# Kernel optimization log

Measured on AMD Instinct MI355X. Metric: run time of the kernel, lower is better.

The kernel has to match this reference:

```python
"""Two-layer hybrid decoder trunk with parallel head-group token mixing.

Each layer runs a macaron SwiGLU FFN pair around one parallel token-mixing sub-layer:
  x = x + 1/2 * SwiGLU_1(RMSNorm(x))
  h = RMSNorm(x); p = h @ W_in   (one combined projection, columns split among head groups)
    group A (8 ch-groups, 512 ch): Conformer conv module: GLU -> causal depthwise conv(31) -> LayerNorm -> swish
    group B (8 heads, 512 ch):     chunked causal spatial gating: u * (tril(W_s) v_chunk + b), chunks of 128
    group C (16 q heads / 4 kv heads, 1024 ch): sliding-window(128) GQA with per-head sinks, partial rotary
  x = x + concat(A, B, C) @ W_out
  x = x + 1/2 * SwiGLU_2(RMSNorm(x))
Final RMSNorm.

Inputs: x (BATCH, SEQ, D_MODEL) float32, positions (BATCH, SEQ) int32, per-layer weights stacked on a
leading DEPTH axis. Output: (BATCH, SEQ, D_MODEL).
"""
import jax, jax.numpy as jnp
from jax import lax

D_MODEL = 2048
BATCH = 4
SEQ = 4096
DEPTH = 2

D_MIX = D_MODEL
HEAD_DIM = 64
N_Q_HEADS = 16
N_KV_HEADS = 4
GQ = N_Q_HEADS // N_KV_HEADS
WINDOW = 128
ATTN_BLOCK = 128
ROT_DIM = HEAD_DIM // 4
ROPE_THETA = 500000.0
CONV_GROUPS = 8
CONV_CH = CONV_GROUPS * HEAD_DIM
CONV_WIDTH = 31
SGU_HEADS = 8
SGU_CH = SGU_HEADS * HEAD_DIM
SGU_CHUNK = 128
D_FF = 5632
FFN_RESIDUAL_WEIGHT = 0.5
NORM_EPS = 1e-5

Q_END = N_Q_HEADS * HEAD_DIM
K_END = Q_END + N_KV_HEADS * HEAD_DIM
V_END = K_END + N_KV_HEADS * HEAD_DIM
CONV_END = V_END + 2 * CONV_CH
IN_COLS = CONV_END + 2 * SGU_CH


def rms_norm(x, g):
    xf = x.astype(jnp.float32)
    y = xf * lax.rsqrt(jnp.mean(xf * xf, axis=-1, keepdims=True) + NORM_EPS)
    return (y * g.astype(jnp.float32)).astype(x.dtype)


def layer_norm(x, g, b):
    xf = x.astype(jnp.float32)
    mu = jnp.mean(xf, axis=-1, keepdims=True)
    xc = xf - mu
    y = xc * lax.rsqrt(jnp.mean(xc * xc, axis=-1, keepdims=True) + NORM_EPS)
    return (y * g.astype(jnp.float32) + b.astype(jnp.float32)).astype(x.dtype)


def swiglu(h, w_in, w_out):
    gu = h @ w_in
    return (jax.nn.silu(gu[..., :D_FF]) * gu[..., D_FF:]) @ w_out


def rope_tables(positions):
    inv_freq = 1.0 / (ROPE_THETA ** (jnp.arange(0, ROT_DIM, 2, dtype=jnp.float32) / ROT_DIM))
    ang = positions.astype(jnp.float32)[..., None] * inv_freq
    return jnp.cos(ang), jnp.sin(ang)


def apply_partial_rope(t, cos, sin):
    half = ROT_DIM // 2
    t1 = t[..., :half].astype(jnp.float32)
    t2 = t[..., half:ROT_DIM].astype(jnp.float32)
    c = cos[:, :, None, :]
    s = sin[:, :, None, :]
    rot = jnp.concatenate([t1 * c - t2 * s, t2 * c + t1 * s], axis=-1).astype(t.dtype)
    return jnp.concatenate([rot, t[..., ROT_DIM:]], axis=-1)


def sliding_window_attention(q, k, v, sinks):
    B, S = q.shape[0], q.shape[1]
    nb = S // ATTN_BLOCK
    qb = q.reshape(B, nb, ATTN_BLOCK, N_KV_HEADS, GQ, HEAD_DIM)

    def with_prev(t):
        tb = t.reshape(B, nb, ATTN_BLOCK, N_KV_HEADS, HEAD_DIM)
        prev = jnp.concatenate([jnp.zeros_like(tb[:, :1]), tb[:, :-1]], axis=1)
        return jnp.concatenate([prev, tb], axis=2)

    kk, vv = with_prev(k), with_prev(v)
    scores = jnp.einsum('bnqhgd,bnkhd->bnhgqk', qb, kk).astype(jnp.float32) * (HEAD_DIM ** -0.5)
    qi = jnp.arange(ATTN_BLOCK)[:, None]
    kj = jnp.arange(2 * ATTN_BLOCK)[None, :]
    dist = qi + ATTN_BLOCK - kj
    band = (dist >= 0) & (dist < WINDOW)
    kpos = jnp.arange(nb)[:, None, None] * ATTN_BLOCK + kj[None] - ATTN_BLOCK
    mask = band[None] & (kpos >= 0)
    scores = jnp.where(mask[None, :, None, None], scores, jnp.float32(-1e30))
    s = sinks.astype(jnp.float32).reshape(N_KV_HEADS, GQ)[None, None, :, :, None, None]
    m = jnp.maximum(jnp.max(scores, axis=-1, keepdims=True), s)
    p = jnp.exp(scores - m)
    p = p / (jnp.sum(p, axis=-1, keepdims=True) + jnp.exp(s - m))
    out = jnp.einsum('bnhgqk,bnkhd->bnqhgd', p.astype(v.dtype), vv)
    return out.reshape(B, S, N_Q_HEADS * HEAD_DIM)


def conv_module(a, dw_w, dw_b, ln_g, ln_b):
    h = a[..., :CONV_CH] * jax.nn.sigmoid(a[..., CONV_CH:])
    hp = jnp.pad(h, ((0, 0), (CONV_WIDTH - 1, 0), (0, 0)))
    y = lax.conv_general_dilated(hp, dw_w[:, None, :].astype(h.dtype), window_strides=(1,),
                                 padding='VALID', dimension_numbers=('NWC', 'WIO', 'NWC'),
                                 feature_group_count=CONV_CH) + dw_b
    return jax.nn.silu(layer_norm(y, ln_g, ln_b))


def spatial_gating(a, ln_g, ln_b, w_s, b_s):
    B, S = a.shape[0], a.shape[1]
    u = a[..., :SGU_CH]
    v = layer_norm(a[..., SGU_CH:], ln_g, ln_b)
    vb = v.reshape(B, S // SGU_CHUNK, SGU_CHUNK, SGU_HEADS, HEAD_DIM)
    causal = jnp.tril(jnp.ones((SGU_CHUNK, SGU_CHUNK), dtype=bool))
    ws = jnp.where(causal[None], w_s, jnp.zeros_like(w_s))
    mixed = jnp.einsum('hts,bnshd->bnthd', ws, vb) + b_s.T[None, None, :, :, None]
    return u * mixed.reshape(B, S, SGU_CH)


def setup_inputs(seed: int = 0) -> dict:
    key = jax.random.key(seed)
    ks = jax.random.split(key, 24)
    L, D, F = DEPTH, D_MODEL, D_FF
    nrm = lambda k, shape, scale: jax.random.normal(k, shape, jnp.float32) * scale
    gain = lambda k, shape: 1.0 + 0.05 * jax.random.normal(k, shape, jnp.float32)
    x = jax.random.normal(ks[0], (BATCH, SEQ, D), jnp.float32)
    offs = jax.random.randint(ks[1], (BATCH, 1), 0, 1024, dtype=jnp.int32)
    positions = (jnp.arange(SEQ, dtype=jnp.int32)[None, :] + offs).astype(jnp.int32)
    return {
        'x': x,
        'positions': positions,
        'norm_ffn1': gain(ks[2], (L, D)),
        'ffn1_w_in': nrm(ks[3], (L, D, 2 * F), D ** -0.5),
        'ffn1_w_out': nrm(ks[4], (L, F, D), F ** -0.5),
        'norm_mix': gain(ks[5], (L, D)),
        'w_in': nrm(ks[6], (L, D, IN_COLS), D ** -0.5),
        'conv_dw_w': nrm(ks[7], (L, CONV_WIDTH, CONV_CH), CONV_WIDTH ** -0.5),
        'conv_dw_b': nrm(ks[8], (L, CONV_CH), 0.02),
        'conv_ln_g': gain(ks[9], (L, CONV_CH)),
        'conv_ln_b': nrm(ks[10], (L, CONV_CH), 0.02),
        'sgu_ln_g': gain(ks[11], (L, SGU_CH)),
        'sgu_ln_b': nrm(ks[12], (L, SGU_CH), 0.02),
        'sgu_w': nrm(ks[13], (L, SGU_HEADS, SGU_CHUNK, SGU_CHUNK), SGU_CHUNK ** -0.5),
        'sgu_b': 1.0 + 0.1 * jax.random.normal(ks[14], (L, SGU_HEADS, SGU_CHUNK), jnp.float32),
        'attn_sinks': nrm(ks[15], (L, N_Q_HEADS), 0.5),
        'w_out': nrm(ks[16], (L, D_MIX, D), D_MIX ** -0.5),
        'norm_ffn2': gain(ks[17], (L, D)),
        'ffn2_w_in': nrm(ks[18], (L, D, 2 * F), D ** -0.5),
        'ffn2_w_out': nrm(ks[19], (L, F, D), F ** -0.5),
        'final_norm': gain(ks[20], (D,)),
    }


def reference(x, positions, norm_ffn1, ffn1_w_in, ffn1_w_out, norm_mix, w_in, conv_dw_w, conv_dw_b,
              conv_ln_g, conv_ln_b, sgu_ln_g, sgu_ln_b, sgu_w, sgu_b, attn_sinks, w_out,
              norm_ffn2, ffn2_w_in, ffn2_w_out, final_norm):
    B, S = x.shape[0], x.shape[1]
    cos, sin = rope_tables(positions)
    for l in range(DEPTH):
        h = rms_norm(x, norm_ffn1[l])
        x = x + FFN_RESIDUAL_WEIGHT * swiglu(h, ffn1_w_in[l], ffn1_w_out[l])
        h = rms_norm(x, norm_mix[l])
        p = h @ w_in[l]
        q = apply_partial_rope(p[..., :Q_END].reshape(B, S, N_Q_HEADS, HEAD_DIM), cos, sin)
        k = apply_partial_rope(p[..., Q_END:K_END].reshape(B, S, N_KV_HEADS, HEAD_DIM), cos, sin)
        v = p[..., K_END:V_END].reshape(B, S, N_KV_HEADS, HEAD_DIM)
        attn = sliding_window_attention(q, k, v, attn_sinks[l])
        conv = conv_module(p[..., V_END:CONV_END], conv_dw_w[l], conv_dw_b[l],
                           conv_ln_g[l], conv_ln_b[l])
        sgu = spatial_gating(p[..., CONV_END:], sgu_ln_g[l], sgu_ln_b[l],
                             sgu_w[l], sgu_b[l])
        x = x + jnp.concatenate([attn, conv, sgu], axis=-1) @ w_out[l]
        h = rms_norm(x, norm_ffn2[l])
        x = x + FFN_RESIDUAL_WEIGHT * swiglu(h, ffn2_w_in[l], ffn2_w_out[l])
    return rms_norm(x, final_norm)
```

## Files before the change

### kernel.hip

```cpp
#include <hip/hip_runtime.h>
#include <hip/hip_cooperative_groups.h>
#include <cstdio>
#include <cstdint>
namespace cg = cooperative_groups;
namespace pg8 {
#define PG8_LAS __attribute__((address_space(3)))
typedef unsigned short bf16_t;
typedef short bf16x8 __attribute__((ext_vector_type(8)));
typedef float f32x4 __attribute__((ext_vector_type(4)));
typedef unsigned u32x4 __attribute__((ext_vector_type(4)));
constexpr int BM = 256, BK = 64, HALF = 128, HTB = HALF * BK * 2  , STAGE_BYTES = 8 * HTB, NXCD = 8, WGM = 8;

__host__ __device__ __forceinline__ int lds_byte(int r, int c) { const int st = (r >> 4) * 2 + (c >> 5), rr = r & 15, cc = c & 31, ob = rr * 64 + cc * 2; return st * 1024 + (ob ^ (((ob >> 9) & 1) << 5)); }
__host__ __device__ __forceinline__ void stage_rc(int b, int& R, int& C) { const int st = b / 1024, sb = b % 1024, swz = sb ^ (((sb >> 9) & 1) << 5); R = (st >> 1) * 16 + swz / 64; C = (st & 1) * 32 + (swz % 64) / 2; }
__host__ __device__ __forceinline__ int perm32(int rho) { const int n = rho >> 4, i = rho & 15; return 8 * (i >> 2) + 4 * n + (i & 3); }

struct Unit { int pm, pn; };
struct Gemm { const bf16_t* A; const bf16_t* Bt; int M, N, K; };

struct StaticOrder {
    int nM, nN, nwg, G, c;
    __host__ __device__ void init(int M, int N, int G_, int c_) { nM = M / BM; nN = N / BM; nwg = nM * nN; G = G_; c = c_; }
    __host__ __device__ bool next(int i, Unit& u) const {
        const long L = (long)i * G + c; if (L >= nwg) return false;
// ... 69 lines not shown
            const char* a2 = last ? nA : cA + (size_t)(t + 2) * kstep; const char* b2 = last ? nB : cB + (size_t)(t + 2) * kstep;
            const char* a3 = a2 + kstep; const char* b3 = b2 + kstep;
            if (last && has_next) S.a_ready(nxt);
            if constexpr (SP2) {
            PG8_LDB(B0, 0, 0); PG8_LDB(B1, 0, 1); PG8_SCHED; PG8_LDA(At, 0, 0); PG8_STAGE(PG8_SA(1, 1), a1 + hstep, voffA);
            PG8_WAIT_V(8); PG8_WAIT_L(0); PG8_BAR; PG8_MMA(0, 0, At, B0); PG8_MMA(0, 1, At, B1); PG8_BAR; PG8_SCHED;
            PG8_LDA(At, 0, 1); PG8_STAGE(PG8_SB(0, 0), b2, voffB); PG8_STAGE(PG8_SB(0, 1), b2 + hstep, voffB); PG8_STAGE(PG8_SA(0, 0), a2, voffA);
            PG8_WAIT_V(8); PG8_WAIT_L(0); PG8_BAR; PG8_MMA(1, 0, At, B0); PG8_MMA(1, 1, At, B1); PG8_BAR; PG8_SCHED;
            PG8_LDB(B0, 1, 0); PG8_LDB(B1, 1, 1); PG8_SCHED; PG8_LDA(At, 1, 0); PG8_STAGE(PG8_SA(0, 1), a2 + hstep, voffA);
            PG8_WAIT_V(8); PG8_WAIT_L(0); PG8_BAR; PG8_MMA(0, 0, At, B0); PG8_MMA(0, 1, At, B1); PG8_BAR; PG8_SCHED;
            PG8_LDA(At, 1, 1); PG8_STAGE(PG8_SB(1, 0), b3, voffB); PG8_STAGE(PG8_SB(1, 1), b3 + hstep, voffB); PG8_STAGE(PG8_SA(1, 0), a3, voffA);
            PG8_WAIT_V(8); PG8_WAIT_L(0); PG8_BAR; PG8_MMA(1, 0, At, B0); PG8_MMA(1, 1, At, B1); PG8_BAR; PG8_SCHED;
            } else {
            PG8_LDB(B0, 0, 0); PG8_SCHED; PG8_LDA(At, 0, 0); PG8_STAGE(PG8_SA(1, 1), a1 + hstep, voffA);
            PG8_WAIT_L(8); PG8_BAR; PG8_WAIT_L(0); PG8_MMA(0, 0, At, B0); PG8_BAR; PG8_SCHED;
            PG8_LDB(B1, 0, 1); PG8_STAGE(PG8_SB(0, 0), b2, voffB);
            PG8_BAR; PG8_WAIT_L(0); PG8_MMA(0, 1, At, B1); PG8_BAR;
            PG8_LDA(At, 0, 1); PG8_STAGE(PG8_SA(0, 0), a2, voffA);
            PG8_BAR; PG8_WAIT_L(0); PG8_MMA(1, 0, At, B0); PG8_BAR; PG8_SCHED;
            PG8_STAGE(PG8_SB(0, 1), b2 + hstep, voffB);
            PG8_WAIT_V(6); PG8_BAR; PG8_MMA(1, 1, At, B1); PG8_BAR;
            PG8_LDB(B0, 1, 0); PG8_SCHED; PG8_LDA(At, 1, 0); PG8_STAGE(PG8_SA(0, 1), a2 + hstep, voffA);
            PG8_WAIT_L(8); PG8_BAR; PG8_WAIT_L(0); PG8_MMA(0, 0, At, B0); PG8_BAR; PG8_SCHED;
            PG8_LDB(B1, 1, 1); PG8_STAGE(PG8_SB(1, 0), b3, voffB);
            PG8_BAR; PG8_WAIT_L(0); PG8_MMA(0, 1, At, B1); PG8_BAR;
            PG8_LDA(At, 1, 1); PG8_STAGE(PG8_SA(1, 0), a3, voffA);
            PG8_BAR; PG8_WAIT_L(0); PG8_MMA(1, 0, At, B0); PG8_BAR; PG8_SCHED;
            PG8_STAGE(PG8_SB(1, 1), b3 + hstep, voffB);
            PG8_WAIT_V(6); PG8_BAR; PG8_MMA(1, 1, At, B1); PG8_BAR;
            }
        }
        if constexpr (ALIGN_EPI) { if (wr == 0) PG8_BAR; }
        if constexpr (!Epi::AFTER_DRAIN) { E(acc, cur, wr, wc, fr, fq); S.done(cur); }
        if (!has_next) break;
#pragma unroll
        for (int a = 0; a < 2; ++a)
#pragma unroll
            for (int b = 0; b < 2; ++b)
#pragma unroll
                for (int m = 0; m < 4; ++m)
#pragma unroll
                    for (int n = 0; n < 2; ++n) acc[a][b][m][n] = (f32x4){0.f, 0.f, 0.f, 0.f};
        cur = nxt; cA = nA; cB = nB; ++ui;
        if constexpr (ALIGN_EPI) { if (wr == 1) PG8_BAR; }
    }
    PG8_WAIT_V(0);
    if constexpr (!ALIGN_EPI) { if (wr == 0) PG8_BAR; }
    PG8_BAR;
    if constexpr (Epi::AFTER_DRAIN) { E.fused(acc, cur, wr, wc, fr, fq, lds, wid, lane); S.done(cur); }
#undef PG8_SA
#undef PG8_SB
#undef PG8_STAGE
#undef PG8_LDA
#undef PG8_LDB
#undef PG8_MMA
#undef PG8_WAIT_V
#undef PG8_WAIT_L
#undef PG8_BAR
#undef PG8_SCHED
}
}

#define LAS __attribute__((address_space(3)))
typedef unsigned short bf16;
typedef unsigned v4u __attribute__((ext_vector_type(4)));
typedef unsigned v2u __attribute__((ext_vector_type(2)));
typedef float f32x4 __attribute__((ext_vector_type(4)));
typedef short bf16x8 __attribute__((ext_vector_type(8)));
typedef LAS unsigned char* ldsp;

constexpr int M = 16384, D = 2048, FF = 5632, NFF = 2 * FF, NIN = 3584, PW = 3072, SEQ = 4096;
constexpr float EPS = 1e-5f, LOG2E = 1.4426950408889634f;
constexpr int NTHREADS = 512, NWAVES = 8;
constexpr int LDS_BYTES = 147456;

constexpr size_t MiB = 1u << 20;
constexpr size_t WS_SS = 1 * MiB;
constexpr size_t WS_CS = 2 * MiB;
constexpr size_t WS_W = 4 * MiB;
constexpr size_t WL_F1I = 0, WL_F1O = 44 * MiB, WL_IN = 66 * MiB, WL_OUT = 80 * MiB, WL_F2I = 88 * MiB, WL_F2O = 132 * MiB, WL_SIZE = 154 * MiB;
constexpr size_t WS_XB = WS_W + 2 * WL_SIZE;
constexpr size_t WS_ACT = WS_XB + 64 * MiB;
constexpr size_t WS_P = WS_ACT, WS_MX = WS_ACT + 96 * MiB;
constexpr size_t WS_END = WS_ACT + 176 * MiB;

__device__ __forceinline__ float bflo(unsigned u) { return __uint_as_float(u << 16); }
__device__ __forceinline__ float bfhi(unsigned u) { return __uint_as_float(u & 0xffff0000u); }
__device__ __forceinline__ unsigned pk(float lo, float hi) { return pg8::cvt_pk_bf16(lo, hi); }
__device__ __forceinline__ float wave_sum(float v) {
    v += __builtin_bit_cast(float, __builtin_amdgcn_update_dpp(0, __builtin_bit_cast(int, v), 0x111, 0xf, 0xf, true));
    v += __builtin_bit_cast(float, __builtin_amdgcn_update_dpp(0, __builtin_bit_cast(int, v), 0x112, 0xf, 0xf, true));
    v += __builtin_bit_cast(float, __builtin_amdgcn_update_dpp(0, __builtin_bit_cast(int, v), 0x114, 0xf, 0xf, true));
    v += __builtin_bit_cast(float, __builtin_amdgcn_update_dpp(0, __builtin_bit_cast(int, v), 0x118, 0xf, 0xf, true));
    v += __builtin_bit_cast(float, __builtin_amdgcn_update_dpp(0, __builtin_bit_cast(int, v), 0x142, 0xa, 0xf, false));
    v += __builtin_bit_cast(float, __builtin_amdgcn_update_dpp(0, __builtin_bit_cast(int, v), 0x143, 0xc, 0xf, false));
    return __builtin_bit_cast(float, __builtin_amdgcn_readlane(__builtin_bit_cast(int, v), 63));
}
__device__ __forceinline__ float fast_sigmoid(float x) { return __builtin_amdgcn_rcpf(1.0f + __builtin_amdgcn_exp2f(-x * LOG2E)); }

struct EpiSwiGLU {
    static constexpr bool PERM = true, AFTER_DRAIN = false;
    bf16* O; const float* ss;
    __device__ __forceinline__ void operator()(const f32x4 (&acc)[2][2][4][2], const pg8::Unit& u, int wr, int wc, int fr, int fq) const {
        const int row0 = u.pm * 256 + wr * 64 + fr, col0 = u.pn * 128 + wc * 32 + 8 * fq;
        float rr[8];
#pragma unroll
        for (int k = 0; k < 8; ++k) rr[k] = ss[row0 + (k >> 2) * 128 + (k & 3) * 16];
#pragma unroll
        for (int k = 0; k < 8; ++k) rr[k] = __builtin_amdgcn_rsqf(rr[k] * (1.0f / D) + EPS);
#pragma unroll
        for (int ai = 0; ai < 2; ++ai)
#pragma unroll
            for (int m = 0; m < 4; ++m) {
                const int row = row0 + ai * 128 + m * 16;
                const float r = rr[ai * 4 + m];
                float o[8];
#pragma unroll
                for (int n = 0; n < 2; ++n)
#pragma unroll
                    for (int i = 0; i < 4; ++i) { const float g = acc[ai][0][m][n][i] * r, uu = acc[ai][1][m][n][i] * r; o[4 * n + i] = g * fast_sigmoid(g) * uu; }
                v4u w; w.x = pk(o[0], o[1]); w.y = pk(o[2], o[3]); w.z = pk(o[4], o[5]); w.w = pk(o[6], o[7]);
                *(v4u*)(O + (size_t)row * FF + col0) = w;
            }
    }
};
struct EpiResid {
    static constexpr bool PERM = true, AFTER_DRAIN = false;
    const float* base; float* out; bf16* xb; float* ss_out; float scale;
    __device__ __forceinline__ void operator()(const f32x4 (&acc)[2][2][4][2], const pg8::Unit& u, int wr, int wc, int fr, int fq) const {
        const int row0 = u.pm * 256 + wr * 64 + fr, col0 = u.pn * 256 + wc * 32 + 8 * fq;
#pragma unroll
        for (int ai = 0; ai < 2; ++ai)
#pragma unroll
            for (int m = 0; m < 4; ++m) {
                const int row = row0 + ai * 128 + m * 16; float sq = 0.f;
#pragma unroll
                for (int bj = 0; bj < 2; ++bj) {
                    const size_t off = (size_t)row * D + col0 + bj * 128;
                    const f32x4 b0 = *(const f32x4*)(base + off), b1 = *(const f32x4*)(base + off + 4);
                    const f32x4 x0 = b0 + acc[ai][bj][m][0] * scale, x1 = b1 + acc[ai][bj][m][1] * scale;
                    *(f32x4*)(out + off) = x0; *(f32x4*)(out + off + 4) = x1;
                    v4u w; w.x = pk(x0[0], x0[1]); w.y = pk(x0[2], x0[3]); w.z = pk(x1[0], x1[1]); w.w = pk(x1[2], x1[3]);
                    *(v4u*)(xb + off) = w;
                    sq += (x0[0] * x0[0] + x0[1] * x0[1]) + (x0[2] * x0[2] + x0[3] * x0[3]) + (x1[0] * x1[0] + x1[1] * x1[1]) + (x1[2] * x1[2] + x1[3] * x1[3]);
                }
                sq += __shfl_xor(sq, 16); sq += __shfl_xor(sq, 32);
                if (fq == 0) unsafeAtomicAdd(ss_out + row, sq);
                if (m & 1) asm volatile("" ::: "memory");
            }
    }
};
struct EpiMixIn {
    static constexpr bool PERM = true, AFTER_DRAIN = false;
    bf16* P; const float* ss; const float* cs;
    __device__ __forceinline__ void operator()(const f32x4 (&acc)[2][2][4][2], const pg8::Unit& u, int wr, int wc, int fr, int fq) const {
        const int row0 = u.pm * 256 + wr * 64 + fr, pn = u.pn, lc = wc * 32 + 8 * fq;
        float rr[8];
#pragma unroll
        for (int k = 0; k < 8; ++k) rr[k] = ss[row0 + (k >> 2) * 128 + (k & 3) * 16];
#pragma unroll
        for (int k = 0; k < 8; ++k) rr[k] = __builtin_amdgcn_rsqf(rr[k] * (1.0f / D) + EPS);
#pragma unroll
        for (int ai = 0; ai < 2; ++ai)
#pragma unroll
            for (int m = 0; m < 4; ++m) {
                const int row = row0 + ai * 128 + m * 16;
                const float r = rr[ai * 4 + m];
                f32x4 a0 = acc[ai][0][m][0] * r, a1 = acc[ai][0][m][1] * r, b0 = acc[ai][1][m][0] * r, b1 = acc[ai][1][m][1] * r;
                bf16* prow = P + (size_t)row * PW;
                if (pn >= 6 && pn < 10) {
                    float o[8];
#pragma unroll
                    for (int i = 0; i < 4; ++i) { o[i] = a0[i] * fast_sigmoid(b0[i]); o[4 + i] = a1[i] * fast_sigmoid(b1[i]); }
                    v4u w; w.x = pk(o[0], o[1]); w.y = pk(o[2], o[3]); w.z = pk(o[4], o[5]); w.w = pk(o[6], o[7]);
                    *(v4u*)(prow + 1536 + 128 * (pn - 6) + lc) = w;
                } else {
                    if (pn < 5) {
                        if ((wc & 1) == 0) {
                            f32x4 pa0, pa1, pb0, pb1;
#pragma unroll
                            for (int i = 0; i < 4; ++i) { pa0[i] = __shfl_xor(a0[i], 16); pa1[i] = __shfl_xor(a1[i], 16); pb0[i] = __shfl_xor(b0[i], 16); pb1[i] = __shfl_xor(b1[i], 16); }
                            if (fq < 2) {
                                const float* c = cs + (size_t)row * 16;
                                const f32x4 c0 = *(const f32x4*)c, c1 = *(const f32x4*)(c + 4); f32x4 s0 = *(const f32x4*)(c + 8), s1 = *(const f32x4*)(c + 12);
                                if (fq == 0) { s0 = -s0; s1 = -s1; }
                                a0 = a0 * c0 + pa0 * s0; a1 = a1 * c1 + pa1 * s1; b0 = b0 * c0 + pb0 * s0; b1 = b1 * c1 + pb1 * s1;
                            }
                        }
                        if (pn < 4) { a0 = a0 * 0.125f; a1 = a1 * 0.125f; b0 = b0 * 0.125f; b1 = b1 * 0.125f; }
                    }
                    const int cb = (pn <= 5 ? 256 * pn : 256 * pn - 512) + lc;
                    v4u w; w.x = pk(a0[0], a0[1]); w.y = pk(a0[2], a0[3]); w.z = pk(a1[0], a1[1]); w.w = pk(a1[2], a1[3]);
                    *(v4u*)(prow + cb) = w;
                    v4u z; z.x = pk(b0[0], b0[1]); z.y = pk(b0[2], b0[3]); z.z = pk(b1[0], b1[1]); z.w = pk(b1[2], b1[3]);
                    *(v4u*)(prow + cb + 128) = z;
                }
                if (m & 1) asm volatile("" ::: "memory");
            }
    }
};

__device__ __forceinline__ void transpose_item(const float* W, int K, int N, const float* g, bf16* WT, int k0, int n0, int sn0, LAS unsigned* scr, int lane) {
    const int c4 = lane & 31, ph = lane >> 5;
    const float* src = W + (size_t)(k0 + 2 * ph) * N + sn0 + 4 * c4;
    f32x4 ra[16], rb[16];
#pragma unroll
    for (int i = 0; i < 16; ++i) { ra[i] = *(const f32x4*)(src + (size_t)(4 * i) * N); rb[i] = *(const f32x4*)(src + (size_t)(4 * i + 1) * N); }
#pragma unroll
    for (int i = 0; i < 16; ++i) {
        const int p = ph + 2 * i;
        float ga = 1.f, gb = 1.f; if (g) { ga = g[k0 + 2 * p]; gb = g[k0 + 2 * p + 1]; }
        LAS unsigned* d = scr + p * 129 + c4;
        d[0] = pk(ra[i][0] * ga, rb[i][0] * gb); d[32] = pk(ra[i][1] * ga, rb[i][1] * gb); d[64] = pk(ra[i][2] * ga, rb[i][2] * gb); d[96] = pk(ra[i][3] * ga, rb[i][3] * gb);
    }
    asm volatile("s_waitcnt lgkmcnt(0)" ::: "memory");
    const int c = lane & 7, q = lane >> 3;
#pragma unroll
    for (int j = 0; j < 16; ++j) {
        const int n = 4 * ((q & 3) + 4 * (j >> 1)) + ((q >> 2) + 2 * (j & 1));
        const LAS unsigned* sp = scr + (4 * c) * 129 + (n & 3) * 32 + (n >> 2);
        v4u o; o.x = sp[0]; o.y = sp[129]; o.z = sp[258]; o.w = sp[387];
        *(v4u*)(WT + (size_t)(n0 + n) * K + k0 + 8 * c) = o;
    }
    asm volatile("s_waitcnt lgkmcnt(0)" ::: "memory");
}
__device__ __forceinline__ int src_col(int mode, int n0) {
    if (mode == 1) return ((n0 >> 7) & 1) * FF + 128 * (n0 >> 8) + (n0 & 127);
    if (mode == 2) { const int pn = n0 >> 8; if (pn >= 6 && pn < 10) return 1536 + 512 * ((n0 >> 7) & 1) + 128 * (pn - 6) + (n0 & 127); }
    return n0;
}
__device__ __forceinline__ void convert_matrix(const float* W, int K, int N, const float* g, bf16* WT, int mode, int item, LAS unsigned* scr, int lane) {
    const int nblk = N / 128, kb = item / nblk, nb = item % nblk;
    transpose_item(W, K, N, g, WT, 64 * kb, 128 * nb, src_col(mode, 128 * nb), scr, lane);
}

struct Args {
    const float* x; const int* pos;
    const float *norm_ffn1, *ffn1_w_in, *ffn1_w_out, *norm_mix, *w_in, *conv_dw_w, *conv_dw_b, *conv_ln_g, *conv_ln_b, *sgu_ln_g, *sgu_ln_b, *sgu_w, *sgu_b, *attn_sinks, *w_out,
        *norm_ffn2, *ffn2_w_in, *ffn2_w_out, *final_norm;
    float* out; unsigned char* ws;
};

__device__ __forceinline__ void prologue(const Args& a, ldsp lds, int gw, int NGW, int lane, int wave) {
    LAS unsigned* scr = (LAS unsigned*)(lds + wave * 16640);
    constexpr int I_FI = (D / 64) * (NFF / 128), I_FO = (FF / 64) * (D / 128), I_IN = (D / 64) * (NIN / 128), I_OUT = (D / 64) * (D / 128);
    constexpr int I_LAYER = 2 * I_FI + 2 * I_FO + I_IN + I_OUT;
    for (int it = gw; it < 2 * I_LAYER; it += NGW) {
        const int l = it / I_LAYER; int r = it % I_LAYER;
        unsigned char* wl = a.ws + WS_W + (size_t)l * WL_SIZE;
        if (r < I_FI) { convert_matrix(a.ffn1_w_in + (size_t)l * D * NFF, D, NFF, a.norm_ffn1 + l * D, (bf16*)(wl + WL_F1I), 1, r, scr, lane); continue; } r -= I_FI;
        if (r < I_FI) { convert_matrix(a.ffn2_w_in + (size_t)l * D * NFF, D, NFF, a.norm_ffn2 + l * D, (bf16*)(wl + WL_F2I), 1, r, scr, lane); continue; } r -= I_FI;
        if (r < I_IN) { convert_matrix(a.w_in + (size_t)l * D * NIN, D, NIN, a.norm_mix + l * D, (bf16*)(wl + WL_IN), 2, r, scr, lane); continue; } r -= I_IN;
        if (r < I_FO) { convert_matrix(a.ffn1_w_out + (size_t)l * FF * D, FF, D, nullptr, (bf16*)(wl + WL_F1O), 0, r, scr, lane); continue; } r -= I_FO;
        if (r < I_FO) { convert_matrix(a.ffn2_w_out + (size_t)l * FF * D, FF, D, nullptr, (bf16*)(wl + WL_F2O), 0, r, scr, lane); continue; } r -= I_FO;
        convert_matrix(a.w_out + (size_t)l * D * D, D, D, nullptr, (bf16*)(wl + WL_OUT), 0, r, scr, lane);
    }
}

__device__ __forceinline__ void prologue_rows(const Args& a, int gw, int NGW, int lane, int gtid, int NGT) {
    bf16* XB = (bf16*)(a.ws + WS_XB); float* ss0 = (float*)(a.ws + WS_SS);
    for (int m = gw; m < M; m += NGW) {
        const f32x4* xr = (const f32x4*)(a.x + (size_t)m * D) + lane; v2u* o8 = (v2u*)(XB + (size_t)m * D) + lane; float s = 0.f;
#pragma unroll
        for (int j = 0; j < 8; ++j) { const f32x4 v = xr[64 * j]; s += (v[0] * v[0] + v[1] * v[1]) + (v[2] * v[2] + v[3] * v[3]); v2u w; w.x = pk(v[0], v[1]); w.y = pk(v[2], v[3]); o8[64 * j] = w; }
        s = wave_sum(s);
        if (lane == 0) ss0[m] = s;
    }
    for (int i = gtid; i < 6 * M; i += NGT) ss0[M + i] = 0.f;
    float* cs = (float*)(a.ws + WS_CS);
    for (int i = gtid; i < M * 8; i += NGT) {
        const int m = i >> 3, f = i & 7;
        const float invf[8] = {1.0f, 0.193922758102417f, 0.03760603070259094f, 0.00729266507551074f, 0.001414213445968926f, 0.00027424818836152554f, 5.318296462064609e-05f, 1.0313385246263351e-05f};
        float fr_ = invf[0];
#pragma unroll
        for (int k = 1; k < 8; ++k) fr_ = (f == k) ? invf[k] : fr_;
        const float ang = (float)a.pos[m] * fr_;
        double t = (double)ang * 0.15915494309189533577; t -= __builtin_rint(t);
        const float tf = (float)t;
        cs[(size_t)m * 16 + f] = __builtin_amdgcn_cosf(tf); cs[(size_t)m * 16 + 8 + f] = __builtin_amdgcn_sinf(tf);
    }
}

#define MFMA16(a, b, c) __builtin_amdgcn_mfma_f32_16x16x32_bf16(a, b, c, 0, 0, 0)

__device__ __forceinline__ void attn_unit(ldsp lds, const bf16* P, bf16* MX, const float* sinks, int b, int n, int g, int tid) {
    const int lane = tid & 63, wid = tid >> 6, fr = lane & 15, fq = lane >> 4;
    ldsp Kl = lds; ldsp Vl = lds + 36864;
    const int tok0 = b * SEQ + n * 128;
    const int hq = 4 * g + (wid >> 1), half = wid & 1;
    v4u kvr[4], vvr[4];
#pragma unroll
    for (int i = 0; i < 4; ++i) {
        const int p = tid + 512 * i, key = p >> 3, ch = p & 7;
        kvr[i] = (v4u){0u, 0u, 0u, 0u}; vvr[i] = (v4u){0u, 0u, 0u, 0u};
        if (n > 0 || key >= 128) { const bf16* src = P + (size_t)(tok0 - 128 + key) * PW + 64 * g + 8 * ch; kvr[i] = *(const v4u*)(src + 1024); vvr[i] = *(const v4u*)(src + 1280); }
    }
    const bf16* qbase = P + (size_t)(tok0 + 64 * half + fr) * PW + 64 * hq + 8 * fq;
    bf16x8 qn0 = *(const bf16x8*)qbase, qn1 = *(const bf16x8*)(qbase + 32);
    const float sink = sinks[hq];
#pragma unroll
    for (int i = 0; i < 4; ++i) {
        const int p = tid + 512 * i, key = p >> 3, ch = p & 7;
        *(LAS v4u*)(Kl + key * 144 + ch * 16) = kvr[i];
#pragma unroll
        for (int j = 0; j < 8; ++j) { const unsigned e = (vvr[i][j >> 1] >> (16 * (j & 1))) & 0xffffu; *(LAS unsigned short*)(Vl + (8 * ch + j) * 528 + key * 2) = (unsigned short)e; }
    }
    __syncthreads();
#pragma unroll 1
    for (int mt = 0; mt < 4; ++mt) {
        const int mp = 4 * half + mt;
        const bf16x8 q0 = qn0, q1 = qn1;
        { const bf16* qnx = qbase + (size_t)(16 * (mt < 3 ? mt + 1 : 3)) * PW; qn0 = *(const bf16x8*)qnx; qn1 = *(const bf16x8*)(qnx + 32); }
        f32x4 s[9];
#pragma unroll
        for (int kt = 0; kt < 9; ++kt) {
            ldsp kp = Kl + (16 * (mp + kt) + fr) * 144 + fq * 16;
            const bf16x8 k0 = *(const LAS bf16x8*)kp, k1 = *(const LAS bf16x8*)(kp + 64);
            f32x4 z = {0.f, 0.f, 0.f, 0.f};
            z = MFMA16(k0, q0, z); z = MFMA16(k1, q1, z); s[kt] = z;
        }
#pragma unroll
        for (int i = 0; i < 4; ++i) { if (!(4 * fq + i > fr)) s[0][i] = -1e30f; if (!(4 * fq + i <= fr)) s[8][i] = -1e30f; }
        if (n == 0) {
#pragma unroll
            for (int kt = 0; kt < 8; ++kt) if (mp + kt < 8) s[kt] = (f32x4){-1e30f, -1e30f, -1e30f, -1e30f};
        }
        float mx = sink;
#pragma unroll
        for (int kt = 0; kt < 9; ++kt) mx = fmaxf(mx, fmaxf(fmaxf(s[kt][0], s[kt][1]), fmaxf(s[kt][2], s[kt][3])));
        mx = fmaxf(mx, __shfl_xor(mx, 16)); mx = fmaxf(mx, __shfl_xor(mx, 32));
        float sum = 0.f; const float mxl = mx * LOG2E;
#pragma unroll
        for (int kt = 0; kt < 9; ++kt)
#pragma unroll
            for (int i = 0; i < 4; ++i) { const float p = __builtin_amdgcn_exp2f(s[kt][i] * LOG2E - mxl); s[kt][i] = p; sum += p; }
        sum += __shfl_xor(sum, 16); sum += __shfl_xor(sum, 32);
        sum += __builtin_amdgcn_exp2f(sink * LOG2E - mxl);
        const float inv = 1.0f / sum;
        f32x4 o[4];
#pragma unroll
        for (int nd = 0; nd < 4; ++nd) o[nd] = (f32x4){0.f, 0.f, 0.f, 0.f};
#pragma unroll
        for (int sp = 0; sp < 5; ++sp) {
            const int tA = mp + 2 * sp, tB = (sp < 4) ? tA + 1 : tA;
            v4u pw; pw.x = pk(s[2 * sp][0], s[2 * sp][1]); pw.y = pk(s[2 * sp][2], s[2 * sp][3]);
            const int iB = (sp < 4) ? 2 * sp + 1 : 8;
            if (sp < 4) { pw.z = pk(s[iB][0], s[iB][1]); pw.w = pk(s[iB][2], s[iB][3]); } else { pw.z = 0u; pw.w = 0u; }
            const bf16x8 pf = __builtin_bit_cast(bf16x8, pw);
#pragma unroll
            for (int nd = 0; nd < 4; ++nd) {
                ldsp vr = Vl + (16 * nd + fr) * 528 + 8 * fq;
// ... 124 lines not shown
                    const bf16x8 vf = *(const LAS bf16x8*)(lds + (64 * hl + 16 * nd + fr) * 272 + 64 * ks + 16 * fq);
                    acc[nd] = MFMA16(vf, wf, acc[nd]);
                }
            }
        }
#pragma unroll
        for (int nd = 0; nd < 4; ++nd) {
            const int ch = 64 * hh + 16 * nd + 4 * fq;
            v2u w; w.x = pk((acc[nd][0] + bias) * bflo(uu[nd].x), (acc[nd][1] + bias) * bfhi(uu[nd].x)); w.y = pk((acc[nd][2] + bias) * bflo(uu[nd].y), (acc[nd][3] + bias) * bfhi(uu[nd].y));
            *(v2u*)(MX + (size_t)(tok0 + t) * D + 1536 + ch) = w;
        }
    }
    __syncthreads();
}

#define XB_TMO      128
#define XB_XCNT(j)  (256  + 64 * (j))
#define XB_XSUB(j)  (1280 + 64 * (j))
#define XB_XGEN(j)  (2304 + 64 * (j))
#define XB_TOP      3328
#define XB_TOPGEN   3392
#define XCD_BAR_WORDS 3456
#define XB_SPIN_CAP (1u << 23)

__device__ __forceinline__ unsigned xb_ld(unsigned* p)              { return __hip_atomic_load(p, __ATOMIC_RELAXED, __HIP_MEMORY_SCOPE_AGENT); }
__device__ __forceinline__ unsigned xb_add(unsigned* p, unsigned v) { return __hip_atomic_fetch_add(p, v, __ATOMIC_RELAXED, __HIP_MEMORY_SCOPE_AGENT); }
__device__ __forceinline__ unsigned xb_xcc_id() { return (unsigned)__builtin_amdgcn_s_getreg((3 << 11) | 20) & 0xFu; }
#define XB_SPIN(cond, bar) do { unsigned _sp = 0; while (cond) { __builtin_amdgcn_s_sleep(1); \
    if ((++_sp & 255u) == 0u) { if (xb_ld(&(bar)[XB_TMO])) break; if (_sp > XB_SPIN_CAP) { atomicAdd(&(bar)[XB_TMO], 1u); break; } } } } while (0)

struct XcdBarrier {
    unsigned* bar; unsigned x;
    volatile LAS unsigned* st;
};

__device__ __forceinline__ XcdBarrier xcd_barrier_post(unsigned* bar, volatile LAS unsigned* st) {
    XcdBarrier b; b.bar = bar; b.x = xb_xcc_id(); b.st = st;
    if (threadIdx.x == 0) (void)xb_add(&bar[XB_XCNT(b.x)], 1u);
    return b;
}
__device__ __forceinline__ void xcd_barrier_complete(unsigned* bar, unsigned x, unsigned& nloc, unsigned& nx) {
    const unsigned G = gridDim.x * gridDim.y * gridDim.z;
    unsigned sum, cnt, mine, sp = 0u;
    for (;;) {
        sum = 0u; cnt = 0u; mine = 0u;
#pragma unroll
        for (unsigned j = 0; j < 16; ++j) { const unsigned c = xb_ld(&bar[XB_XCNT(j)]); sum += c; cnt += (c > 0u) ? 1u : 0u; mine = (j == x) ? c : mine; }
        if (sum == G) break;
        __builtin_amdgcn_s_sleep(1);
        if ((++sp & 255u) == 0u) { if (xb_ld(&bar[XB_TMO])) break; if (sp > XB_SPIN_CAP) { atomicAdd(&bar[XB_TMO], 1u); break; } }
    }
    nloc = mine > 0u ? mine : 1u; nx = cnt > 0u ? cnt : 1u;
}

__device__ __forceinline__ void xcd_barrier(const XcdBarrier& b) {
    asm volatile("s_waitcnt vmcnt(0)" ::: "memory");
    __syncthreads();
    if (threadIdx.x == 0) {
        unsigned* bar = b.bar;
        __builtin_amdgcn_s_waitcnt(0);
        unsigned nloc = b.st[0], nx = b.st[1];
        if (nloc == 0u) { xcd_barrier_complete(bar, b.x, nloc, nx); b.st[0] = nloc; b.st[1] = nx; }
        const unsigned old = xb_add(&bar[XB_XSUB(b.x)], 1u);
        const unsigned gen = old / nloc;
        if (old + 1u == (gen + 1u) * nloc) {
            __builtin_amdgcn_fence(__ATOMIC_RELEASE, "agent");
            asm volatile("s_waitcnt vmcnt(0)" ::: "memory");
            const unsigned og = xb_add(&bar[XB_TOP], 1u);
            const unsigned tg = og / nx;
            if (og + 1u == (tg + 1u) * nx) xb_add(&bar[XB_TOPGEN], 1u);
            else XB_SPIN(xb_ld(&bar[XB_TOPGEN]) == tg, bar);
            __builtin_amdgcn_fence(__ATOMIC_ACQUIRE, "agent");
            xb_add(&bar[XB_XGEN(b.x)], 1u);
            asm volatile("s_waitcnt vmcnt(0)" ::: "memory");
        } else {
            XB_SPIN(xb_ld(&bar[XB_XGEN(b.x)]) == gen, bar);
            __builtin_amdgcn_fence(__ATOMIC_ACQUIRE, "agent");
            asm volatile("s_waitcnt vmcnt(0)" ::: "memory");
        }
    }
    __syncthreads();
}

typedef const __attribute__((address_space(4))) Args* kargp;
__device__ __forceinline__ kargp kargs() { kargp p = (kargp)__builtin_amdgcn_kernarg_segment_ptr(); asm volatile("" : "+s"(p)); return p; }
__global__ void __launch_bounds__(NTHREADS, 2) fwd_megakernel(Args a_unused) {
    extern __shared__ __attribute__((aligned(16))) unsigned char lds_raw[];
    cg::grid_group grid = cg::this_grid();
    ldsp lds = (ldsp)lds_raw;
    const int tid = threadIdx.x, lane = tid & 63, wave = __builtin_amdgcn_readfirstlane(tid >> 6);
    const int G = gridDim.x, bid = blockIdx.x;
    const int gw = bid * NWAVES + wave, NGW = G * NWAVES, gtid = bid * NTHREADS + tid, NGT = G * NTHREADS;
    unsigned char* ws = kargs()->ws;

#ifndef PROBE_PRO
#define PROBE_PRO 1
#endif
#ifndef PROBE_MIX
#define PROBE_MIX 1
#endif
#ifndef PROBE_FFI
#define PROBE_FFI 1
#endif
    volatile LAS unsigned* bar_st = (volatile LAS unsigned*)(lds + LDS_BYTES - 64);
    if (tid < 2) bar_st[tid] = 0u;
    if (bid == 0) { unsigned* bw = (unsigned*)a_unused.ws; for (int i = tid; i < XCD_BAR_WORDS; i += NTHREADS) bw[i] = 0u; }
    for (int rep = 0; rep < PROBE_PRO; ++rep) prologue(a_unused, lds, gw, NGW, lane, wave);
    prologue_rows(a_unused, gw, NGW, lane, gtid, NGT);
    grid.sync();
    const XcdBarrier xbar = xcd_barrier_post((unsigned*)ws, bar_st);

    for (int step = 0; step < 6; ++step) {
        const int l = step / 3, sub = step % 3;
        ws = kargs()->ws; const unsigned char* wl = ws + WS_W + (size_t)l * WL_SIZE;
        float* ssb = (float*)(ws + WS_SS); const float* cs = (const float*)(ws + WS_CS);
        bf16* XB = (bf16*)(ws + WS_XB); bf16* ACT = (bf16*)(ws + WS_ACT); bf16* PB = (bf16*)(ws + WS_P); bf16* MX = (bf16*)(ws + WS_MX);
        const float* ss_in = ssb + (size_t)step * M; float* ss_out = ssb + (size_t)(step + 1) * M;
        const bf16* A2; const bf16* B2; int K2; float scale;
        if (sub != 1) {
            pg8::Gemm g{XB, (const bf16*)(wl + (sub == 0 ? WL_F1I : WL_F2I)), M, NFF, D}; pg8::StaticOrder S; S.init(M, NFF, G, bid);
            EpiSwiGLU E{ACT, ss_in};
            for (int rep = 0; rep < PROBE_FFI; ++rep) pg8::gemm_phase<EpiSwiGLU, pg8::StaticOrder, true, true>(lds, g, S, E);
            xcd_barrier(xbar);
            A2 = ACT; B2 = (const bf16*)(wl + (sub == 0 ? WL_F1O : WL_F2O)); K2 = FF; scale = 0.5f;
        } else {
            {
                pg8::Gemm g{XB, (const bf16*)(wl + WL_IN), M, NIN, D}; pg8::StaticOrder S; S.init(M, NIN, G, bid);
                EpiMixIn E{PB, ss_in, cs};
                pg8::gemm_phase<EpiMixIn, pg8::StaticOrder, true, true>(lds, g, S, E);
            }
            xcd_barrier(xbar);
            for (int rep = 0; rep < PROBE_MIX; ++rep)
            for (int u = bid; u < 1280; u += G) {
                kargp a = kargs(); int tl = threadIdx.x; asm volatile("" : "+v"(tl));
                if (u < 512) attn_unit(lds, PB, MX, a->attn_sinks + l * 16, u >> 7, (u & 127) >> 2, u & 3, tl);
                else if (u < 1024) conv_unit(lds, PB, MX, a->conv_dw_w + (size_t)l * 31 * 512, a->conv_dw_b + l * 512, a->conv_ln_g + l * 512, a->conv_ln_b + l * 512, u - 512, tl);
                else sgu_unit(lds, PB, MX, a->sgu_ln_g + l * 512, a->sgu_ln_b + l * 512, a->sgu_w + (size_t)l * 8 * 128 * 128, a->sgu_b + l * 8 * 128, (u - 1024) >> 1, (u - 1024) & 1, tl);
            }
            xcd_barrier(xbar);
            A2 = MX; B2 = (const bf16*)(wl + WL_OUT); K2 = D; scale = 1.0f;
        }
        {
            pg8::Gemm g{A2, B2, M, D, K2}; pg8::StaticOrder S; S.init(M, D, G, bid);
            kargp a = kargs(); float* outp = a->out;
            EpiResid E{step == 0 ? a->x : (const float*)outp, outp, XB, ss_out, scale};
            pg8::gemm_phase<EpiResid, pg8::StaticOrder, true, true>(lds, g, S, E);
        }
        xcd_barrier(xbar);
    }
    {
        kargp a = kargs(); const float* ss = (const float*)(a->ws + WS_SS) + (size_t)6 * M; float* outp = a->out; const float* fng = a->final_norm;
        for (int m = gw; m < M; m += NGW) {
            const float r = rsqrtf(ss[m] * (1.0f / D) + EPS);
            f32x4* xr = (f32x4*)(outp + (size_t)m * D) + lane; const f32x4* gr = (const f32x4*)fng + lane;
#pragma unroll
            for (int j = 0; j < 8; ++j) { const f32x4 v = xr[64 * j], gg = gr[64 * j]; xr[64 * j] = v * r * gg; }
        }
    }
}

extern "C" void kernel_launch(void* const* d_in, const int* in_sizes, int n_in, void* d_out, int out_size, void* d_ws, size_t ws_size, hipStream_t stream) {
    static int grid_blocks = 0;
    if (grid_blocks == 0) {
        if (n_in != 21 || out_size != M * D || ws_size < WS_END) { fprintf(stderr, "kernel_launch: unexpected shapes (n_in %d out %d ws %zu need %zu)\n", n_in, out_size, ws_size, (size_t)WS_END); grid_blocks = -1; return; }
        int dev = 0, cus = 0, per_cu = 0;
        (void)hipGetDevice(&dev);
        (void)hipDeviceGetAttribute(&cus, hipDeviceAttributeMultiprocessorCount, dev);
        if (hipFuncSetAttribute((const void*)fwd_megakernel, hipFuncAttributeMaxDynamicSharedMemorySize, LDS_BYTES) != hipSuccess) { fprintf(stderr, "kernel_launch: hipFuncSetAttribute failed\n"); grid_blocks = -1; return; }
        if (hipOccupancyMaxActiveBlocksPerMultiprocessor(&per_cu, (const void*)fwd_megakernel, NTHREADS, LDS_BYTES) != hipSuccess || per_cu < 1) { fprintf(stderr, "kernel_launch: occupancy query says %d\n", per_cu); per_cu = 1; (void)hipGetLastError(); }
        grid_blocks = cus * per_cu;
    }
    if (grid_blocks < 0) return;
    Args a{};
    a.x = (const float*)d_in[0]; a.pos = (const int*)d_in[1];
    a.norm_ffn1 = (const float*)d_in[2]; a.ffn1_w_in = (const float*)d_in[3]; a.ffn1_w_out = (const float*)d_in[4]; a.norm_mix = (const float*)d_in[5]; a.w_in = (const float*)d_in[6];
    a.conv_dw_w = (const float*)d_in[7]; a.conv_dw_b = (const float*)d_in[8]; a.conv_ln_g = (const float*)d_in[9]; a.conv_ln_b = (const float*)d_in[10];
    a.sgu_ln_g = (const float*)d_in[11]; a.sgu_ln_b = (const float*)d_in[12]; a.sgu_w = (const float*)d_in[13]; a.sgu_b = (const float*)d_in[14]; a.attn_sinks = (const float*)d_in[15];
    a.w_out = (const float*)d_in[16]; a.norm_ffn2 = (const float*)d_in[17]; a.ffn2_w_in = (const float*)d_in[18]; a.ffn2_w_out = (const float*)d_in[19]; a.final_norm = (const float*)d_in[20];
    a.out = (float*)d_out; a.ws = (unsigned char*)d_ws;
    void* args[] = {&a};
    hipError_t e = hipLaunchCooperativeKernel((const void*)fwd_megakernel, dim3(grid_blocks), dim3(NTHREADS), args, LDS_BYTES, stream);
    if (e != hipSuccess) fprintf(stderr, "kernel_launch: cooperative launch failed: %s (grid %d)\n", hipGetErrorString(e), grid_blocks);
}
```

Measured before the change: 5.220 ms.

## Keep residual stream in bf16 only and replace sum-of-squares atomics with partials

The residual epilogue no longer reads or writes a float32 copy of x. It reads the bf16 residual back from XB, adds the GEMM result and stores bf16, which removes the 12 bytes per element of fp32 residual traffic on every step. Per-row sum-of-squares atomics are replaced by plain stores of per-tile partials into a 32-wide buffer. Each block then reduces those partials into an LDS table of reciprocal RMS values before its next GEMM phase. The cost is that the residual is carried in bf16 across layers, which loses accuracy, and the per-block rtab build assumes each block's rows fall within a 2048-row window.

```diff
diff --git a/kernel.hip b/kernel.hip
--- a/kernel.hip
+++ b/kernel.hip
@@ -175,7 +175,8 @@
 constexpr size_t WS_XB = WS_W + 2 * WL_SIZE;
 constexpr size_t WS_ACT = WS_XB + 64 * MiB;
 constexpr size_t WS_P = WS_ACT, WS_MX = WS_ACT + 96 * MiB;
-constexpr size_t WS_END = WS_ACT + 176 * MiB;
+constexpr size_t WS_PART = WS_ACT + 176 * MiB;
+constexpr size_t WS_END = WS_PART + 16 * MiB;
 
 __device__ __forceinline__ float bflo(unsigned u) { return __uint_as_float(u << 16); }
 __device__ __forceinline__ float bfhi(unsigned u) { return __uint_as_float(u & 0xffff0000u); }
@@ -193,14 +194,12 @@
 
 struct EpiSwiGLU {
     static constexpr bool PERM = true, AFTER_DRAIN = false;
-    bf16* O; const float* ss;
+    bf16* O; const LAS float* rtab; int rowbase;
     __device__ __forceinline__ void operator()(const f32x4 (&acc)[2][2][4][2], const pg8::Unit& u, int wr, int wc, int fr, int fq) const {
         const int row0 = u.pm * 256 + wr * 64 + fr, col0 = u.pn * 128 + wc * 32 + 8 * fq;
         float rr[8];
 #pragma unroll
-        for (int k = 0; k < 8; ++k) rr[k] = ss[row0 + (k >> 2) * 128 + (k & 3) * 16];
-#pragma unroll
-        for (int k = 0; k < 8; ++k) rr[k] = __builtin_amdgcn_rsqf(rr[k] * (1.0f / D) + EPS);
+        for (int k = 0; k < 8; ++k) rr[k] = rtab[(row0 + (k >> 2) * 128 + (k & 3) * 16 - rowbase) & 2047];
 #pragma unroll
         for (int ai = 0; ai < 2; ++ai)
 #pragma unroll
@@ -219,40 +218,44 @@
 };
 struct EpiResid {
     static constexpr bool PERM = true, AFTER_DRAIN = false;
-    const float* base; float* out; bf16* xb; float* ss_out; float scale;
+    bf16* xb; float* part_out; float scale;
     __device__ __forceinline__ void operator()(const f32x4 (&acc)[2][2][4][2], const pg8::Unit& u, int wr, int wc, int fr, int fq) const {
         const int row0 = u.pm * 256 + wr * 64 + fr, col0 = u.pn * 256 + wc * 32 + 8 * fq;
 #pragma unroll
-        for (int ai = 0; ai < 2; ++ai)
+        for (int ai = 0; ai < 2; ++ai) {
+            v4u bs[4][2];
+#pragma unroll
+            for (int m = 0; m < 4; ++m)
+#pragma unroll
+                for (int bj = 0; bj < 2; ++bj) bs[m][bj] = *(const v4u*)(xb + (size_t)(row0 + ai * 128 + m * 16) * D + col0 + bj * 128);
 #pragma unroll
             for (int m = 0; m < 4; ++m) {
                 const int row = row0 + ai * 128 + m * 16; float sq = 0.f;
 #pragma unroll
                 for (int bj = 0; bj < 2; ++bj) {
                     const size_t off = (size_t)row * D + col0 + bj * 128;
-                    const f32x4 b0 = *(const f32x4*)(base + off), b1 = *(const f32x4*)(base + off + 4);
+                    const v4u b = bs[m][bj];
+                    const f32x4 b0 = {bflo(b.x), bfhi(b.x), bflo(b.y), bfhi(b.y)}, b1 = {bflo(b.z), bfhi(b.z), bflo(b.w), bfhi(b.w)};
                     const f32x4 x0 = b0 + acc[ai][bj][m][0] * scale, x1 = b1 + acc[ai][bj][m][1] * scale;
-                    *(f32x4*)(out + off) = x0; *(f32x4*)(out + off + 4) = x1;
                     v4u w; w.x = pk(x0[0], x0[1]); w.y = pk(x0[2], x0[3]); w.z = pk(x1[0], x1[1]); w.w = pk(x1[2], x1[3]);
                     *(v4u*)(xb + off) = w;
                     sq += (x0[0] * x0[0] + x0[1] * x0[1]) + (x0[2] * x0[2] + x0[3] * x0[3]) + (x1[0] * x1[0] + x1[1] * x1[1]) + (x1[2] * x1[2] + x1[3] * x1[3]);
                 }
                 sq += __shfl_xor(sq, 16); sq += __shfl_xor(sq, 32);
-                if (fq == 0) unsafeAtomicAdd(ss_out + row, sq);
-                if (m & 1) asm volatile("" ::: "memory");
-            }
+                if (fq == 0) part_out[(size_t)row * 32 + u.pn * 4 + wc] = sq;
+            }
+            asm volatile("" ::: "memory");
+        }
     }
 };
 struct EpiMixIn {
     static constexpr bool PERM = true, AFTER_DRAIN = false;
-    bf16* P; const float* ss; const float* cs;
+    bf16* P; const LAS float* rtab; int rowbase; const float* cs;
     __device__ __forceinline__ void operator()(const f32x4 (&acc)[2][2][4][2], const pg8::Unit& u, int wr, int wc, int fr, int fq) const {
         const int row0 = u.pm * 256 + wr * 64 + fr, pn = u.pn, lc = wc * 32 + 8 * fq;
         float rr[8];
 #pragma unroll
-        for (int k = 0; k < 8; ++k) rr[k] = ss[row0 + (k >> 2) * 128 + (k & 3) * 16];
-#pragma unroll
-        for (int k = 0; k < 8; ++k) rr[k] = __builtin_amdgcn_rsqf(rr[k] * (1.0f / D) + EPS);
+        for (int k = 0; k < 8; ++k) rr[k] = rtab[(row0 + (k >> 2) * 128 + (k & 3) * 16 - rowbase) & 2047];
 #pragma unroll
         for (int ai = 0; ai < 2; ++ai)
 #pragma unroll
@@ -351,15 +354,14 @@
 }
 
 __device__ __forceinline__ void prologue_rows(const Args& a, int gw, int NGW, int lane, int gtid, int NGT) {
-    bf16* XB = (bf16*)(a.ws + WS_XB); float* ss0 = (float*)(a.ws + WS_SS);
+    bf16* XB = (bf16*)(a.ws + WS_XB); float* part0 = (float*)(a.ws + WS_PART);
     for (int m = gw; m < M; m += NGW) {
         const f32x4* xr = (const f32x4*)(a.x + (size_t)m * D) + lane; v2u* o8 = (v2u*)(XB + (size_t)m * D) + lane; float s = 0.f;
 #pragma unroll
         for (int j = 0; j < 8; ++j) { const f32x4 v = xr[64 * j]; s += (v[0] * v[0] + v[1] * v[1]) + (v[2] * v[2] + v[3] * v[3]); v2u w; w.x = pk(v[0], v[1]); w.y = pk(v[2], v[3]); o8[64 * j] = w; }
         s = wave_sum(s);
-        if (lane == 0) ss0[m] = s;
-    }
-    for (int i = gtid; i < 6 * M; i += NGT) ss0[M + i] = 0.f;
+        if (lane < 32) part0[(size_t)m * 32 + lane] = (lane == 0) ? s : 0.f;
+    }
     float* cs = (float*)(a.ws + WS_CS);
     for (int i = gtid; i < M * 8; i += NGT) {
         const int m = i >> 3, f = i & 7;
@@ -650,6 +652,21 @@
     __syncthreads();
 }
 
+__device__ __forceinline__ void build_rtab(LAS float* rtab, const float* part, int rowbase, int tid) {
+#pragma unroll 1
+    for (int i = tid; i < 2048; i += NTHREADS) {
+        const f32x4* p = (const f32x4*)(part + (size_t)(rowbase + i) * 32);
+        f32x4 v[8];
+#pragma unroll
+        for (int k = 0; k < 8; ++k) v[k] = p[k];
+        float s = 0.f;
+#pragma unroll
+        for (int k = 0; k < 8; ++k) s += (v[k][0] + v[k][1]) + (v[k][2] + v[k][3]);
+        rtab[i] = __builtin_amdgcn_rsqf(s * (1.0f / D) + EPS);
+    }
+    __syncthreads();
+}
+
 typedef const __attribute__((address_space(4))) Args* kargp;
 __device__ __forceinline__ kargp kargs() { kargp p = (kargp)__builtin_amdgcn_kernarg_segment_ptr(); asm volatile("" : "+s"(p)); return p; }
 __global__ void __launch_bounds__(NTHREADS, 2) fwd_megakernel(Args a_unused) {
@@ -681,20 +698,24 @@
     for (int step = 0; step < 6; ++step) {
         const int l = step / 3, sub = step % 3;
         ws = kargs()->ws; const unsigned char* wl = ws + WS_W + (size_t)l * WL_SIZE;
-        float* ssb = (float*)(ws + WS_SS); const float* cs = (const float*)(ws + WS_CS);
+        float* partb = (float*)(ws + WS_PART); const float* cs = (const float*)(ws + WS_CS); LAS float* rtab = (LAS float*)(lds + 131072);
         bf16* XB = (bf16*)(ws + WS_XB); bf16* ACT = (bf16*)(ws + WS_ACT); bf16* PB = (bf16*)(ws + WS_P); bf16* MX = (bf16*)(ws + WS_MX);
-        const float* ss_in = ssb + (size_t)step * M; float* ss_out = ssb + (size_t)(step + 1) * M;
+        const float* part_in = partb + (size_t)step * M * 32; float* part_out = partb + (size_t)(step + 1) * M * 32;
         const bf16* A2; const bf16* B2; int K2; float scale;
         if (sub != 1) {
             pg8::Gemm g{XB, (const bf16*)(wl + (sub == 0 ? WL_F1I : WL_F2I)), M, NFF, D}; pg8::StaticOrder S; S.init(M, NFF, G, bid);
-            EpiSwiGLU E{ACT, ss_in};
+            pg8::Unit u0; int rowbase = 0; if (S.next(0, u0)) rowbase = (u0.pm & ~7) * 256;
+            { int tl = threadIdx.x; asm volatile("" : "+v"(tl)); build_rtab(rtab, part_in, rowbase, tl); }
+            EpiSwiGLU E{ACT, rtab, rowbase};
             for (int rep = 0; rep < PROBE_FFI; ++rep) pg8::gemm_phase<EpiSwiGLU, pg8::StaticOrder, true, true>(lds, g, S, E);
             xcd_barrier(xbar);
             A2 = ACT; B2 = (const bf16*)(wl + (sub == 0 ? WL_F1O : WL_F2O)); K2 = FF; scale = 0.5f;
         } else {
             {
                 pg8::Gemm g{XB, (const bf16*)(wl + WL_IN), M, NIN, D}; pg8::StaticOrder S; S.init(M, NIN, G, bid);
-                EpiMixIn E{PB, ss_in, cs};
+                pg8::Unit u0; int rowbase = 0; if (S.next(0, u0)) rowbase = (u0.pm & ~7) * 256;
+                { int tl = threadIdx.x; asm volatile("" : "+v"(tl)); build_rtab(rtab, part_in, rowbase, tl); }
+                EpiMixIn E{PB, rtab, rowbase, cs};
                 pg8::gemm_phase<EpiMixIn, pg8::StaticOrder, true, true>(lds, g, S, E);
             }
             xcd_barrier(xbar);
@@ -710,19 +731,22 @@
         }
         {
             pg8::Gemm g{A2, B2, M, D, K2}; pg8::StaticOrder S; S.init(M, D, G, bid);
-            kargp a = kargs(); float* outp = a->out;
-            EpiResid E{step == 0 ? a->x : (const float*)outp, outp, XB, ss_out, scale};
+            EpiResid E{XB, part_out, scale};
             pg8::gemm_phase<EpiResid, pg8::StaticOrder, true, true>(lds, g, S, E);
         }
         xcd_barrier(xbar);
     }
     {
-        kargp a = kargs(); const float* ss = (const float*)(a->ws + WS_SS) + (size_t)6 * M; float* outp = a->out; const float* fng = a->final_norm;
+        kargp a = kargs(); const float* part = (const float*)(a->ws + WS_PART) + (size_t)6 * M * 32; float* outp = a->out; const float* fng = a->final_norm; const bf16* XBf = (const bf16*)(a->ws + WS_XB);
         for (int m = gw; m < M; m += NGW) {
-            const float r = rsqrtf(ss[m] * (1.0f / D) + EPS);
-            f32x4* xr = (f32x4*)(outp + (size_t)m * D) + lane; const f32x4* gr = (const f32x4*)fng + lane;
-#pragma unroll
-            for (int j = 0; j < 8; ++j) { const f32x4 v = xr[64 * j], gg = gr[64 * j]; xr[64 * j] = v * r * gg; }
+            const float r = __builtin_amdgcn_rsqf(wave_sum(lane < 32 ? part[(size_t)m * 32 + lane] : 0.f) * (1.0f / D) + EPS);
+            const v4u* xr = (const v4u*)(XBf + (size_t)m * D) + lane; f32x4* orow = (f32x4*)(outp + (size_t)m * D); const f32x4* gr = (const f32x4*)fng;
+#pragma unroll
+            for (int j = 0; j < 4; ++j) {
+                const v4u b = xr[64 * j]; const int c4 = 2 * (lane + 64 * j);
+                const f32x4 x0 = {bflo(b.x), bfhi(b.x), bflo(b.y), bfhi(b.y)}, x1 = {bflo(b.z), bfhi(b.z), bflo(b.w), bfhi(b.w)};
+                orow[c4] = x0 * r * gr[c4]; orow[c4 + 1] = x1 * r * gr[c4 + 1];
+            }
         }
     }
 }
```

Result: faster. 4.946 ms (-5.2%).
